# Optimization experiments

Measured on AMD Instinct MI355X. Metric: run time of the kernel, lower is better.

The kernel has to match this reference:

```python
import math
import jax, jax.numpy as jnp
from jax import lax

D_MODEL = 2048
BATCH = 4
SEQ = 4096
DEPTH = 1
DEC_BATCH = 8
DEC_SEQ = 64
PAST_LEN = 1024

CHUNK = 64
A_HEADS = 8
A_DK = 128
A_DV = 128
A_QK = A_HEADS * A_DK
A_WIDTH = A_HEADS * A_DV
B_HEADS = 8
B_DH = 64
B_DV = 2 * B_DH
B_QK = B_HEADS * 2 * B_DH
B_WIDTH = B_HEADS * B_DV
MIX_WIDTH = A_WIDTH + B_WIDTH
IN_SPLITS = [A_QK, 2 * A_QK, 2 * A_QK + A_WIDTH, 2 * A_QK + 2 * A_WIDTH,
             2 * A_QK + 2 * A_WIDTH + B_QK, 2 * A_QK + 2 * A_WIDTH + 2 * B_QK]
IN_COLS = 2 * A_QK + 2 * A_WIDTH + 2 * B_QK + B_WIDTH
Q_BLOCK = 128
PEER_HEADS = 8
N_KEYS = 128
N_EXPERTS = N_KEYS * N_KEYS
PEER_TOPK = 16
PEER_DQ = 256
PEER_DHALF = PEER_DQ // 2
TOKEN_BLOCK = 128
LN_EPS = 1e-5
RMS_EPS = 1e-5
DEEPNORM_ALPHA = (2.0 * DEPTH) ** 0.25
DEEPNORM_BETA = (8.0 * DEPTH) ** -0.25


def layer_norm(x, g, b):
    xf = x.astype(jnp.float32)
    mu = jnp.mean(xf, axis=-1, keepdims=True)
    var = jnp.mean(jnp.square(xf - mu), axis=-1, keepdims=True)
    return ((xf - mu) * lax.rsqrt(var + LN_EPS)).astype(x.dtype) * g + b


def rms_norm(x, g):
    xf = x.astype(jnp.float32)
    return (xf * lax.rsqrt(jnp.mean(xf * xf, axis=-1, keepdims=True) + RMS_EPS)) * g


def hgrn2_recurrence(q, k, log_f, v, s0):
    bsz, length, h, _ = q.shape
    dv = v.shape[-1]
    c = min(CHUNK, length)
    n = length // c

    def chunks(t):
        return jnp.moveaxis(t.astype(jnp.float32).reshape(bsz, n, c, h, t.shape[-1]), 1, 0)

    causal = jnp.tril(jnp.ones((c, c), dtype=bool))[None, :, :, None, None]

    def step(s, inp):
        qc, kc, lfc, vc = inp
        b = jnp.cumsum(lfc, axis=1)
        decay = jnp.exp(jnp.where(causal, b[:, :, None] - b[:, None, :], -jnp.inf))
        scores = jnp.einsum('bthk,bshk,btshk->bhts', qc, kc, decay)
        o = (jnp.einsum('bhts,bshv->bthv', scores, vc)
             + jnp.einsum('bthk,bhkv->bthv', qc * jnp.exp(b), s))
        b_end = b[:, -1]
        s_new = (jnp.exp(b_end)[..., None] * s
                 + jnp.einsum('bshk,bshv->bhkv', kc * jnp.exp(b_end[:, None] - b), vc))
        return s_new, o

    s_fin, o = lax.scan(step, s0.astype(jnp.float32),
                        (chunks(q), chunks(k), chunks(log_f), chunks(v)))
    return jnp.moveaxis(o, 0, 1).reshape(bsz, length, h, dv), s_fin


def diff_attend(q, k, v, qpos, kpos, lam):
    slopes = 2.0 ** (-8.0 * jnp.arange(1, B_HEADS + 1, dtype=jnp.float32) / B_HEADS)
    s = jnp.einsum('bthmd,bshmd->bhmts', q, k).astype(jnp.float32) * (B_DH ** -0.5)
    dist = jnp.abs(qpos[:, None] - kpos[None, :]).astype(jnp.float32)
    visible = (kpos[None, :] // CHUNK) <= (qpos[:, None] // CHUNK)
    bias = jnp.where(visible[None], -slopes[:, None, None] * dist[None], -jnp.inf)
    p = jax.nn.softmax(s + bias[None, :, None], axis=-1)
    w = p[:, :, 0] - lam * p[:, :, 1]
    return jnp.einsum('bhts,bshv->bthv', w.astype(v.dtype), v)


def diff_attention_prompt(q, k, v, lam):
    bsz, length = q.shape[0], q.shape[1]
    nq = length // Q_BLOCK
    qb = jnp.moveaxis(q.reshape(bsz, nq, Q_BLOCK, B_HEADS, 2, B_DH), 1, 0)
    kpos = jnp.arange(length)

    def block(args):
        qi, i = args
        qpos = i * Q_BLOCK + jnp.arange(Q_BLOCK)
        return diff_attend(qi, k, v, qpos, kpos, lam)

    out = lax.map(block, (qb, jnp.arange(nq)))
    return jnp.moveaxis(out, 0, 1).reshape(bsz, length, B_HEADS, B_DV)


def peer(x, wq, sub_keys, u, v):
    bsz, length, d = x.shape
    n = bsz * length
    pad = (-n) % TOKEN_BLOCK
    xb = jnp.pad(x.reshape(n, d), ((0, pad), (0, 0))).reshape(-1, TOKEN_BLOCK, d)

    def block(xt):
        q = (xt @ wq).reshape(TOKEN_BLOCK, PEER_HEADS, 2, PEER_DHALF)
        s = jnp.einsum('thcd,hckd->thck', q, sub_keys).astype(jnp.float32)
        sv, si = lax.top_k(s, PEER_TOPK)
        cand = (sv[:, :, 0, :, None] + sv[:, :, 1, None, :]).reshape(TOKEN_BLOCK, PEER_HEADS, -1)
        cid = (si[:, :, 0, :, None] * N_KEYS + si[:, :, 1, None, :]).reshape(TOKEN_BLOCK, PEER_HEADS, -1)
        cv, ci = lax.top_k(cand, PEER_TOPK)
        eidx = jnp.take_along_axis(cid, ci, axis=-1)
        g = jax.nn.softmax(cv, axis=-1)
        act = jax.nn.gelu(jnp.einsum('thkd,td->thk', u[eidx], xt).astype(jnp.float32), approximate=False)
        return jnp.einsum('thk,thkd->td', (g * act).astype(xt.dtype), v[eidx])

    y = lax.map(block, xb).reshape(-1, d)[:n]
    return y.reshape(bsz, length, d)


def trunk_layer(x, past_k, past_v, s0, lb, lam, lam_init, w_in, a_norm_g, b_norm_g, w_out,
                ln1_g, ln1_b, peer_wq, peer_sub_keys, peer_u, peer_v, ln2_g, ln2_b):
    bsz, length, _ = x.shape
    qa, fa, ia, ga, qb, kb, vb = jnp.split(jnp.einsum('bld,dc->blc', x, w_in), IN_SPLITS, axis=-1)

    f = lb + (1.0 - lb) * jax.nn.sigmoid(fa.astype(jnp.float32))
    a_heads = lambda t, dd: t.reshape(bsz, length, A_HEADS, dd)
    if s0 is None:
        s0 = jnp.zeros((bsz, A_HEADS, A_DK, A_DV), jnp.float32)
    o_a, s_new = hgrn2_recurrence(a_heads(qa, A_DK), a_heads(1.0 - f, A_DK),
                                  a_heads(jnp.log(f), A_DK), a_heads(ia, A_DV), s0)
    o_a = rms_norm(o_a, a_norm_g) * jax.nn.sigmoid(a_heads(ga, A_DV).astype(jnp.float32))

    q = qb.reshape(bsz, length, B_HEADS, 2, B_DH)
    k_new = kb.reshape(bsz, length, B_HEADS, 2 * B_DH)
    v_new = vb.reshape(bsz, length, B_HEADS, B_DV)
    if past_k is None:
        o_b = diff_attention_prompt(q, k_new.reshape(bsz, length, B_HEADS, 2, B_DH), v_new, lam)
    else:
        past = past_k.shape[1]
        k_all = jnp.concatenate([past_k.astype(k_new.dtype), k_new], axis=1)
        v_all = jnp.concatenate([past_v.astype(v_new.dtype), v_new], axis=1)
        qpos = past + jnp.arange(length)
        kpos = jnp.arange(past + length)
        o_b = diff_attend(q, k_all.reshape(bsz, past + length, B_HEADS, 2, B_DH), v_all, qpos, kpos, lam)
    o_b = rms_norm(o_b, b_norm_g) * (1.0 - lam_init)

    merged = jnp.concatenate([o_a.reshape(bsz, length, A_WIDTH),
                              o_b.reshape(bsz, length, B_WIDTH)], axis=-1).astype(x.dtype)
    x = layer_norm(DEEPNORM_ALPHA * x + merged @ w_out, ln1_g, ln1_b)
    x = layer_norm(DEEPNORM_ALPHA * x + peer(x, peer_wq, peer_sub_keys, peer_u, peer_v), ln2_g, ln2_b)
    return x, k_new, v_new, s_new


def setup_inputs(seed: int = 0) -> dict:
    key = jax.random.key(seed)
    ks = jax.random.split(key, 24)
    f32 = jnp.float32
    nrm = lambda k, shape, s: jax.random.normal(k, shape, f32) * s
    beta = DEEPNORM_BETA
    col_scale = jnp.concatenate([jnp.ones((2 * A_QK,), f32), jnp.full((A_WIDTH,), beta, f32),
                                 jnp.ones((A_WIDTH + 2 * B_QK,), f32), jnp.full((B_WIDTH,), beta, f32)])
    return {
        "x_prompt": nrm(ks[0], (BATCH, SEQ, D_MODEL), 1.0),
        "x_sample": nrm(ks[1], (DEC_BATCH, DEC_SEQ, D_MODEL), 1.0),
        "cache_k": nrm(ks[2], (DEPTH, DEC_BATCH, PAST_LEN, B_HEADS, 2 * B_DH), 1.0),
        "cache_v": nrm(ks[3], (DEPTH, DEC_BATCH, PAST_LEN, B_HEADS, B_DV), 0.5),
        "state_hgrn": nrm(ks[4], (DEPTH, DEC_BATCH, A_HEADS, A_DK, A_DV), 0.5),
        "w_in": nrm(ks[5], (DEPTH, D_MODEL, IN_COLS), D_MODEL ** -0.5) * col_scale,
        "hgrn_lb": nrm(ks[6], (DEPTH + 1, A_QK), 0.1),
        "hgrn_norm_g": 1.0 + nrm(ks[7], (DEPTH, A_DV), 0.02),
        "diff_lq1": nrm(ks[8], (DEPTH, B_DH), 0.1),
        "diff_lk1": nrm(ks[9], (DEPTH, B_DH), 0.1),
        "diff_lq2": nrm(ks[10], (DEPTH, B_DH), 0.1),
        "diff_lk2": nrm(ks[11], (DEPTH, B_DH), 0.1),
        "diff_norm_g": 1.0 + nrm(ks[12], (DEPTH, B_DV), 0.02),
        "w_out": nrm(ks[13], (DEPTH, MIX_WIDTH, D_MODEL), beta * MIX_WIDTH ** -0.5),
        "ln1_g": 1.0 + nrm(ks[14], (DEPTH, D_MODEL), 0.02),
        "ln1_b": nrm(ks[15], (DEPTH, D_MODEL), 0.02),
        "peer_wq": nrm(ks[16], (DEPTH, D_MODEL, PEER_HEADS * PEER_DQ), D_MODEL ** -0.5),
        "peer_sub_keys": nrm(ks[17], (DEPTH, PEER_HEADS, 2, N_KEYS, PEER_DHALF), PEER_DHALF ** -0.5),
        "peer_u": nrm(ks[18], (DEPTH, N_EXPERTS, D_MODEL), D_MODEL ** -0.5),
        "peer_v": nrm(ks[19], (DEPTH, N_EXPERTS, D_MODEL), beta * PEER_HEADS ** -0.5),
        "ln2_g": 1.0 + nrm(ks[20], (DEPTH, D_MODEL), 0.02),
        "ln2_b": nrm(ks[21], (DEPTH, D_MODEL), 0.02),
    }


def reference(x_prompt, x_sample, cache_k, cache_v, state_hgrn, w_in, hgrn_lb, hgrn_norm_g,
              diff_lq1, diff_lk1, diff_lq2, diff_lk2, diff_norm_g, w_out, ln1_g, ln1_b,
              peer_wq, peer_sub_keys, peer_u, peer_v, ln2_g, ln2_b):
    lower_bounds = jnp.cumsum(jax.nn.softmax(hgrn_lb.astype(jnp.float32), axis=0), axis=0)
    y_p, y_s = x_prompt, x_sample
    kp_l, vp_l, sp_l, ks_l, vs_l, ss_l = [], [], [], [], [], []
    for l in range(DEPTH):
        lam_init = 0.8 - 0.6 * math.exp(-0.3 * l)
        lam = (jnp.exp(jnp.sum(diff_lq1[l].astype(jnp.float32) * diff_lk1[l].astype(jnp.float32)))
               - jnp.exp(jnp.sum(diff_lq2[l].astype(jnp.float32) * diff_lk2[l].astype(jnp.float32)))
               + lam_init)
        shared = (lower_bounds[l], lam, lam_init, w_in[l], hgrn_norm_g[l], diff_norm_g[l], w_out[l],
                  ln1_g[l], ln1_b[l], peer_wq[l], peer_sub_keys[l], peer_u[l], peer_v[l], ln2_g[l], ln2_b[l])
        y_p, kp, vp, sp = trunk_layer(y_p, None, None, None, *shared)
        y_s, kn, vn, sn = trunk_layer(y_s, cache_k[l], cache_v[l], state_hgrn[l], *shared)
        kp_l.append(kp); vp_l.append(vp); sp_l.append(sp)
        ks_l.append(kn); vs_l.append(vn); ss_l.append(sn)
    return (y_p, y_s, jnp.stack(kp_l), jnp.stack(vp_l), jnp.stack(sp_l),
            jnp.stack(ks_l), jnp.stack(vs_l), jnp.stack(ss_l))
```

## Files before the change

kernel.hip:

```cpp
#include <hip/hip_runtime.h>
#include <hip/hip_cooperative_groups.h>
#include <stdint.h>
#include <cstdio>
namespace cg = cooperative_groups;

typedef unsigned short bf16_t;
typedef short bf16x8 __attribute__((ext_vector_type(8)));
typedef float f32x4 __attribute__((ext_vector_type(4)));
typedef unsigned u32x4 __attribute__((ext_vector_type(4)));
typedef unsigned u32x2 __attribute__((ext_vector_type(2)));

#define NTOK 16896
#define NPTOK 16384
#define LDS_BYTES 65536

#define OUT_Y   0
#define OUT_KP  34603008
#define OUT_VP  51380224
#define OUT_SP  68157440
#define OUT_KS  68681728
#define OUT_VS  69206016
#define OUT_SS  69730304

constexpr size_t SZ_XB     = (size_t)NTOK * 2048 * 2;
// ... 97 lines not shown
}

__device__ void phase0(const Params& p, char* lds) {
  int tid_o = threadIdx.x; asm volatile("" : "+v"(tid_o)); const int tid = tid_o, bid = blockIdx.x;
  const size_t gtid = (size_t)bid * 256 + tid, gsz = (size_t)gridDim.x * 256;
  if (bid == 0) {
    if (tid < 64) {
      float a = p.lq1[tid] * p.lk1[tid], b = p.lq2[tid] * p.lk2[tid];
      a = wave_sum(a); b = wave_sum(b);
      if (tid == 0) ((float*)(p.ws + OFF_CTR))[16] = expf(a) - expf(b) + 0.2f;
    }
    float* LB = (float*)(p.ws + OFF_LB);
    for (int k = tid; k < 1024; k += 256) {
      float a0 = p.hgrn_lb[k], a1 = p.hgrn_lb[1024 + k];
      LB[k] = 1.0f / (1.0f + expf(a1 - a0));
    }
  }
  {
    bf16_t* XB = (bf16_t*)(p.ws + OFF_XB);
    const size_t nch = (size_t)NTOK * 2048 / 8;
    for (size_t c = gtid; c < nch; c += gsz) {
      size_t e = c * 8;
      const float* src = (e < (size_t)NPTOK * 2048) ? (p.x_prompt + e) : (p.x_sample + (e - (size_t)NPTOK * 2048));
      conv8(src, XB + e);
    }
  }
  {
    bf16_t* KS = (bf16_t*)(p.ws + OFF_KS);
    for (size_t c = gtid; c < (size_t)1048576; c += gsz) {
      int d8 = c & 15, h = (c >> 4) & 7, s = (c >> 7) & 1023, b = (int)(c >> 17);
      conv8(p.cache_k + c * 8, KS + ((size_t)((b * 8 + h) * 1088 + s) * 128 + d8 * 8));
    }
  }
  {
    bf16_t* VTS = (bf16_t*)(p.ws + OFF_VTS);
    for (size_t i = gtid; i < (size_t)2097152; i += gsz) {
      int vc = i & 127, s4 = (i >> 7) & 255, h = (i >> 15) & 7, b = (int)(i >> 18);
      const float* src = p.cache_v + ((size_t)(b * 1024 + s4 * 4) * 8 + h) * 128 + vc;
      float v0 = src[0], v1 = src[1024], v2 = src[2048], v3 = src[3072];
      u32x2 o = {pk_bf16(v0, v1), pk_bf16(v2, v3)};
      *(u32x2*)(VTS + ((size_t)((b * 8 + h) * 128 + vc) * 1088 + s4 * 4)) = o;
    }
  }
  {
    bf16_t* SKB = (bf16_t*)(p.ws + OFF_SKB);
    for (size_t c = gtid; c < (size_t)32768; c += gsz) conv8(p.subk + c * 8, SKB + c * 8);
  }
  transpose_conv(p.w_in, (bf16_t*)(p.ws + OFF_WINT), 2048, 7168, lds);
  transpose_conv(p.w_out, (bf16_t*)(p.ws + OFF_WOUTT), 2048, 2048, lds);
  transpose_conv(p.wq, (bf16_t*)(p.ws + OFF_WQT), 2048, 2048, lds);
}

template <bool SWAP>
__device__ __forceinline__ void gemm_compute_tile(const char* cur, int aoff, int boff, int sw, int fq, f32x4 (&acc)[4][4]) {
#pragma unroll
  for (int ks = 0; ks < 2; ++ks) {
    bf16x8 af[4], bfr[4];
    const int ch = ((ks * 4 + fq) ^ sw) << 4;
#pragma unroll
    for (int m = 0; m < 4; ++m) af[m] = *(const bf16x8*)(cur + aoff + m * 2048 + ch);
#pragma unroll
    for (int n = 0; n < 4; ++n) bfr[n] = *(const bf16x8*)(cur + boff + n * 2048 + ch);
#pragma unroll
    for (int m = 0; m < 4; ++m)
#pragma unroll
      for (int n = 0; n < 4; ++n)
        acc[m][n] = SWAP ? mfma16(bfr[n], af[m], acc[m][n]) : mfma16(af[m], bfr[n], acc[m][n]);
  }
}

template <bool SWAP>
__device__ __forceinline__ void gemm_mainloop(const bf16_t* A, const bf16_t* B,
                                              int row0, int col0, int K, char* lds, f32x4 (&acc)[4][4]) {
  int tid_o = threadIdx.x; asm volatile("" : "+v"(tid_o)); const int tid = tid_o, lane = tid & 63, wave = tid >> 6;
  const int wm = wave >> 1, wn = wave & 1, fr = lane & 15, fq = lane >> 4;
  const int lrow = tid >> 3, lc = tid & 7;
  const int cl = lc ^ (lrow & 7);
  const bf16_t* ga = A + (size_t)(row0 + lrow) * K + cl * 8;
  const bf16_t* gb = B + (size_t)(col0 + lrow) * K + cl * 8;
  const int loff = tid * 16;
#define G_STAGE(BUF, KT) { _Pragma("unroll") for (int i = 0; i < 4; ++i) { \
      __builtin_amdgcn_global_load_lds((const unsigned*)(ga + (size_t)i * 32 * K + (KT) * 64), (unsigned*)((BUF) + loff + i * 4096), 16, 0, 0); \
      __builtin_amdgcn_global_load_lds((const unsigned*)(gb + (size_t)i * 32 * K + (KT) * 64), (unsigned*)((BUF) + 16384 + loff + i * 4096), 16, 0, 0); } }
  const int nkt = K >> 6;
  G_STAGE(lds, 0);
  __syncthreads();
  const int aoff = (wm * 64 + fr) * 128, boff = 16384 + (wn * 64 + fr) * 128;
  const int sw = fr & 7;
  for (int kt = 0; kt < nkt; ++kt) {
    char* cur = lds + (kt & 1) * 32768;
    char* nxt = lds + ((kt + 1) & 1) * 32768;
    if (kt + 1 < nkt) G_STAGE(nxt, kt + 1);
    gemm_compute_tile<SWAP>(cur, aoff, boff, sw, fq, acc);
    __syncthreads();
  }
#undef G_STAGE
}

template <int MT, bool SWAP>
__device__ __forceinline__ void gemm_mainloop_big(const bf16_t* A, const bf16_t* B,
                                                  int row0, int col0, int K, char* lds, f32x4 (&acc)[MT][4]) {
  int tid_o = threadIdx.x; asm volatile("" : "+v"(tid_o)); const int tid = tid_o, lane = tid & 63, wave = tid >> 6;
  const int wm = wave >> 1, wn = wave & 1, fr = lane & 15, fq = lane >> 4;
  const int lrow = tid >> 3, lc = tid & 7;
  const int cl = lc ^ (lrow & 7);
  const bf16_t* ga = A + (size_t)(row0 + lrow) * K + cl * 8;
  const bf16_t* gb = B + (size_t)(col0 + lrow) * K + cl * 8;
  const int loff = tid * 16;
  const int nkt = K >> 6;
  constexpr int BOFF = MT * 32 * 128;
  const int aoff = (wm * (MT * 16) + fr) * 128, boff = BOFF + (wn * 64 + fr) * 128;
  const int sw = fr & 7;
  for (int kt = 0; kt < nkt; ++kt) {
#pragma unroll
    for (int i = 0; i < MT; ++i)
      __builtin_amdgcn_global_load_lds((const unsigned*)(ga + (size_t)i * 32 * K + kt * 64), (unsigned*)(lds + loff + i * 4096), 16, 0, 0);
#pragma unroll
    for (int i = 0; i < 4; ++i)
      __builtin_amdgcn_global_load_lds((const unsigned*)(gb + (size_t)i * 32 * K + kt * 64), (unsigned*)(lds + BOFF + loff + i * 4096), 16, 0, 0);
    __syncthreads();
#pragma unroll
    for (int ks = 0; ks < 2; ++ks) {
      bf16x8 af[MT], bfr[4];
      const int ch = ((ks * 4 + fq) ^ sw) << 4;
#pragma unroll
      for (int m = 0; m < MT; ++m) af[m] = *(const bf16x8*)(lds + aoff + m * 2048 + ch);
#pragma unroll
      for (int n = 0; n < 4; ++n) bfr[n] = *(const bf16x8*)(lds + boff + n * 2048 + ch);
#pragma unroll
      for (int m = 0; m < MT; ++m)
#pragma unroll
        for (int n = 0; n < 4; ++n)
          acc[m][n] = SWAP ? mfma16(bfr[n], af[m], acc[m][n]) : mfma16(af[m], bfr[n], acc[m][n]);
    }
    __syncthreads();
  }
}

template <bool SWAP>
__device__ void gemm1_tile(const Params& p, int mt, int nt, char* lds) {
  f32x4 acc[8][4];
#pragma unroll
  for (int m = 0; m < 8; ++m)
#pragma unroll
    for (int n = 0; n < 4; ++n) acc[m][n] = (f32x4){0.f, 0.f, 0.f, 0.f};
  gemm_mainloop_big<8, SWAP>((const bf16_t*)(p.ws + OFF_XB), (const bf16_t*)(p.ws + OFF_WINT), mt * 256, nt * 128, 2048, lds, acc);
  int tidv = threadIdx.x; asm volatile("" : "+v"(tidv));
  const int tid = tidv, lane = tid & 63, wave = tid >> 6;
  const int wm = wave >> 1, wn = wave & 1, fr = lane & 15, fq = lane >> 4;
  const int seg = nt >> 3, h = nt & 7;
  const bool samp = (mt * 256 >= NPTOK);
  if (SWAP) {
    const float* LB = (const float*)(p.ws + OFF_LB);
#pragma unroll
    for (int m = 0; m < 8; ++m) {
      const int tok = mt * 256 + wm * 128 + m * 16 + fr;
#pragma unroll
      for (int n = 0; n < 4; ++n) {
        const int cl = wn * 64 + n * 16 + fq * 4;
        const int kidx = h * 128 + cl;
        f32x4 v = acc[m][n];
        if (seg == 0) {
          u32x2 o = {pk_bf16(v.x, v.y), pk_bf16(v.z, v.w)};
          *(u32x2*)((bf16_t*)(p.ws + OFF_QA) + (size_t)tok * 1024 + kidx) = o;
        } else if (seg == 1) {
          f32x4 lb = *(const f32x4*)(LB + kidx);
          f32x4 o;
          o.x = lb.x + (1.f - lb.x) / (1.f + __expf(-v.x));
          o.y = lb.y + (1.f - lb.y) / (1.f + __expf(-v.y));
          o.z = lb.z + (1.f - lb.z) / (1.f + __expf(-v.z));
          o.w = lb.w + (1.f - lb.w) / (1.f + __expf(-v.w));
          *(f32x4*)((float*)(p.ws + OFF_LOGF) + (size_t)tok * 1024 + kidx) = o;
        } else if (seg == 3) {
          float s0 = 1.f / (1.f + __expf(-v.x)), s1 = 1.f / (1.f + __expf(-v.y));
          float s2 = 1.f / (1.f + __expf(-v.z)), s3 = 1.f / (1.f + __expf(-v.w));
          u32x2 o = {pk_bf16(s0, s1), pk_bf16(s2, s3)};
          *(u32x2*)((bf16_t*)(p.ws + OFF_GA) + (size_t)tok * 1024 + kidx) = o;
        } else if (seg == 4) {
          const float sc = 0.18033688011112042f;
          u32x2 o = {pk_bf16(v.x * sc, v.y * sc), pk_bf16(v.z * sc, v.w * sc)};
          *(u32x2*)((bf16_t*)(p.ws + OFF_QB) + (size_t)tok * 1024 + kidx) = o;
        } else {
          u32x2 o = {pk_bf16(v.x, v.y), pk_bf16(v.z, v.w)};
          if (!samp) {
            *(f32x4*)(p.out + OUT_KP + (size_t)tok * 1024 + kidx) = v;
            const int b = tok >> 12, t = tok & 4095;
            *(u32x2*)((bf16_t*)(p.ws + OFF_KP) + ((size_t)((b * 8 + h) * 4096 + t) * 128 + cl)) = o;
          } else {
            const int ts = tok - NPTOK;
            *(f32x4*)(p.out + OUT_KS + (size_t)ts * 1024 + kidx) = v;
            const int b = ts >> 6, t = ts & 63;
            *(u32x2*)((bf16_t*)(p.ws + OFF_KS) + ((size_t)((b * 8 + h) * 1088 + 1024 + t) * 128 + cl)) = o;
          }
        }
      }
    }
  } else {
#pragma unroll
    for (int m = 0; m < 8; ++m) {
      const int tok0 = mt * 256 + wm * 128 + m * 16 + fq * 4;
#pragma unroll
      for (int n = 0; n < 4; ++n) {
        const int cl = wn * 64 + n * 16 + fr;
        f32x4 v = acc[m][n];
        u32x2 o = {pk_bf16(v.x, v.y), pk_bf16(v.z, v.w)};
        if (seg == 2) {
          bf16_t* IAT = (bf16_t*)(p.ws + OFF_IAT);
          if (!samp) {
            const int b = tok0 >> 12, t = tok0 & 4095;
            *(u32x2*)(IAT + ((size_t)((b * 8 + h) * 128 + cl) * 4096 + t)) = o;
          } else {
            const int ts = tok0 - NPTOK, b = ts >> 6, t = ts & 63;
            *(u32x2*)(IAT + (size_t)32 * 128 * 4096 + ((size_t)((b * 8 + h) * 128 + cl) * 64 + t)) = o;
          }
        } else {
          if (!samp) {
            float* ov = p.out + OUT_VP + (size_t)tok0 * 1024 + h * 128 + cl;
            ov[0] = v.x; ov[1024] = v.y; ov[2048] = v.z; ov[3072] = v.w;
            const int b = tok0 >> 12, t = tok0 & 4095;
            *(u32x2*)((bf16_t*)(p.ws + OFF_VTP) + ((size_t)((b * 8 + h) * 128 + cl) * 4096 + t)) = o;
          } else {
            const int ts = tok0 - NPTOK, b = ts >> 6, t = ts & 63;
            float* ov = p.out + OUT_VS + (size_t)ts * 1024 + h * 128 + cl;
            ov[0] = v.x; ov[1024] = v.y; ov[2048] = v.z; ov[3072] = v.w;
            *(u32x2*)((bf16_t*)(p.ws + OFF_VTS) + ((size_t)((b * 8 + h) * 128 + cl) * 1088 + 1024 + t)) = o;
          }
        }
      }
    }
  }
}

__device__ void phase1(const Params& p, char* lds) {
  const int xcd = blockIdx.x & 7, lb = blockIdx.x >> 3, nbx = gridDim.x >> 3;
  const int nM = NTOK / 256, nNx = 7;
  for (int li = lb; li < nM * nNx; li += nbx) {
    const int mt = li / nNx, nt = (li % nNx) * 8 + xcd;
    const int seg = nt >> 3;
    if (seg == 2 || seg == 6) gemm1_tile<false>(p, mt, nt, lds);
    else gemm1_tile<true>(p, mt, nt, lds);
  }
}

template <int MODE, int MT>
__device__ void gemm23_tile(const Params& p, int row0, int nt, char* lds) {
  const bf16_t* A = (const bf16_t*)(p.ws + (MODE == 0 ? OFF_MERGED : OFF_X1B));
  const bf16_t* B = (const bf16_t*)(p.ws + (MODE == 0 ? OFF_WOUTT : OFF_WQT));
  f32x4 acc[MT][4];
#pragma unroll
  for (int m = 0; m < MT; ++m)
#pragma unroll
    for (int n = 0; n < 4; ++n) acc[m][n] = (f32x4){0.f, 0.f, 0.f, 0.f};
  if (MT == 4) gemm_mainloop<true>(A, B, row0, nt * 128, 2048, lds, (f32x4(&)[4][4])acc);
  else gemm_mainloop_big<MT, true>(A, B, row0, nt * 128, 2048, lds, acc);
  int tid_o = threadIdx.x; asm volatile("" : "+v"(tid_o)); const int tid = tid_o, lane = tid & 63, wave = tid >> 6;
  const int wm = wave >> 1, wn = wave & 1, fr = lane & 15, fq = lane >> 4;
#pragma unroll
  for (int m = 0; m < MT; ++m) {
    const int tok = row0 + wm * (MT * 16) + m * 16 + fr;
#pragma unroll
    for (int n = 0; n < 4; ++n) {
      const int col = nt * 128 + wn * 64 + n * 16 + fq * 4;
      f32x4 v = acc[m][n];
      if (MODE == 0) {
        const float* xin = (tok < NPTOK) ? (p.x_prompt + (size_t)tok * 2048) : (p.x_sample + (size_t)(tok - NPTOK) * 2048);
        f32x4 xv = *(const f32x4*)(xin + col);
        const float al = 1.189207115002721f;
        u32x2 o = {pk_bf16(al * xv.x + v.x, al * xv.y + v.y), pk_bf16(al * xv.z + v.z, al * xv.w + v.w)};
        *(u32x2*)((bf16_t*)(p.ws + OFF_X1B) + (size_t)tok * 2048 + col) = o;
      } else {
        u32x2 o = {pk_bf16(v.x, v.y), pk_bf16(v.z, v.w)};
        *(u32x2*)((bf16_t*)(p.ws + OFF_QP) + (size_t)tok * 2048 + col) = o;
      }
    }
  }
}

template <int MODE>
__device__ void gemm23(const Params& p, char* lds) {
  const int xcd = blockIdx.x & 7, lb = blockIdx.x >> 3, nbx = gridDim.x >> 3;
  for (int li = lb; li < 64 * 2; li += nbx) gemm23_tile<MODE, 8>(p, (li >> 1) * 256, (li & 1) * 8 + xcd, lds);
  for (int li = lb; li < 4 * 2; li += nbx) gemm23_tile<MODE, 4>(p, NPTOK + (li >> 1) * 128, (li & 1) * 8 + xcd, lds);
}

__device__ void hgrn_item(const Params& p, int kind, int b, int h, char* lds, int mode, int c0) {
  int tid_o = threadIdx.x; asm volatile("" : "+v"(tid_o)); const int tid = tid_o, lane = tid & 63, w = tid >> 6, fr = lane & 15, fq = lane >> 4;
  const int tokbase = kind == 0 ? b * 4096 : NPTOK + b * 64;
  const int c_begin = mode == 0 ? 0 : c0, nch = mode == 0 ? (kind == 0 ? 64 : 1) : c0 + 1;
  u32x2* LSb = (u32x2*)(p.ws + OFF_LS) + ((size_t)((b * 8 + h) * 64 + c0) * 16) * 256 + tid;
  const bf16_t* IATb = (const bf16_t*)(p.ws + OFF_IAT) +
      (kind == 0 ? (size_t)((b * 8 + h) * 128) * 4096 : (size_t)32 * 128 * 4096 + (size_t)((b * 8 + h) * 128) * 64);
  const int iat_stride = kind == 0 ? 4096 : 64;
  const float* LOGF = (const float*)(p.ws + OFF_LOGF);
  const bf16_t* QA = (const bf16_t*)(p.ws + OFF_QA);
  const bf16_t* GA = (const bf16_t*)(p.ws + OFF_GA);
  bf16_t* MERGED = (bf16_t*)(p.ws + OFF_MERGED);

  f32x4 S[8][2];
  if (mode == 2) {
#pragma unroll
    for (int kt = 0; kt < 8; ++kt)
#pragma unroll
      for (int vv = 0; vv < 2; ++vv) {
        u32x2 t = LSb[(kt * 2 + vv) * 256];
        S[kt][vv] = (f32x4){bflo(t.x), bfhi(t.x), bflo(t.y), bfhi(t.y)};
      }
// ... 136 lines not shown
#pragma unroll
      for (int vv = 0; vv < 2; ++vv)
        sf[vv] = mk8(pk_bf16(S[2 * ks][vv].x, S[2 * ks][vv].y), pk_bf16(S[2 * ks][vv].z, S[2 * ks][vv].w),
                     pk_bf16(S[2 * ks + 1][vv].x, S[2 * ks + 1][vv].y), pk_bf16(S[2 * ks + 1][vv].z, S[2 * ks + 1][vv].w));
#pragma unroll
      for (int tt = 0; tt < 4; ++tt) {
        const int t = 16 * tt + fr;
        const int c0 = 4 * ks + (fq >> 1), c1 = 4 * ks + 2 + (fq >> 1);
        u32x2 q0 = *(const u32x2*)(L + t * 256 + ((c0 ^ (t & 15)) << 4) + ((fq & 1) << 3));
        u32x2 q1 = *(const u32x2*)(L + t * 256 + ((c1 ^ (t & 15)) << 4) + ((fq & 1) << 3));
        bf16x8 qp = mk8(q0, q1);
#pragma unroll
        for (int vv = 0; vv < 2; ++vv) O[vv][tt] = mfma16(sf[vv], qp, O[vv][tt]);
      }
    }
    }
    __syncthreads();
#pragma unroll
    for (int ss = 0; ss < 2; ++ss) {
      bf16x8 vf[2];
#pragma unroll
      for (int vv = 0; vv < 2; ++vv) vf[vv] = vfr[ss][vv];
      if (mode != 1) {
#pragma unroll
      for (int tt = 0; tt < 4; ++tt) {
        const int t = 16 * tt + fr;
        bf16x8 pf = *(const bf16x8*)(L + 49152 + t * 128 + (((4 * ss + fq) ^ (t & 7)) << 4));
#pragma unroll
        for (int vv = 0; vv < 2; ++vv) O[vv][tt] = mfma16(vf[vv], pf, O[vv][tt]);
      }
      }
      if (mode != 2) {
#pragma unroll
      for (int kt = 0; kt < 8; ++kt) {
        const int r = 16 * kt + fr;
        bf16x8 kf = *(const bf16x8*)(L + 32768 + r * 128 + (((4 * ss + fq) ^ (r & 7)) << 4));
#pragma unroll
        for (int vv = 0; vv < 2; ++vv) S[kt][vv] = mfma16(kf, vf[vv], S[kt][vv]);
      }
      }
    }
    if (mode != 2) {
#pragma unroll
    for (int kt = 0; kt < 8; ++kt) {
      f32x4 d = *(const f32x4*)(Dl + 16 * kt + 4 * fq);
#pragma unroll
      for (int vv = 0; vv < 2; ++vv) { S[kt][vv].x *= d.x; S[kt][vv].y *= d.y; S[kt][vv].z *= d.z; S[kt][vv].w *= d.w; }
    }
    }
    if (mode == 1 && tid < 128) ((float*)(p.ws + OFF_DBUF))[(size_t)((b * 8 + h) * 64 + c) * 128 + tid] = Dl[tid];
    if (mode != 1) {
#pragma unroll
    for (int tt = 0; tt < 4; ++tt) {
      float ss = 0.f;
#pragma unroll
      for (int vv = 0; vv < 2; ++vv) ss += O[vv][tt].x * O[vv][tt].x + O[vv][tt].y * O[vv][tt].y + O[vv][tt].z * O[vv][tt].z + O[vv][tt].w * O[vv][tt].w;
      ss += __shfl_xor(ss, 16);
      ss += __shfl_xor(ss, 32);
      if (fq == 0) part[w * 64 + 16 * tt + fr] = ss;
    }
    __syncthreads();
#pragma unroll
    for (int tt = 0; tt < 4; ++tt) {
      const int t = 16 * tt + fr;
      const float tot = part[t] + part[64 + t] + part[128 + t] + part[192 + t];
      const float r = rsqrtf(tot * (1.f / 128.f) + 1e-5f);
      const size_t tok = (size_t)(tok0 + t);
#pragma unroll
      for (int vv = 0; vv < 2; ++vv) {
        const int v0 = h * 128 + 32 * w + 16 * vv + 4 * fq;
        u32x2 gt = *(const u32x2*)(GA + tok * 1024 + v0);
        float o0 = O[vv][tt].x * r * gn[vv].x * bflo(gt.x);
        float o1 = O[vv][tt].y * r * gn[vv].y * bfhi(gt.x);
        float o2 = O[vv][tt].z * r * gn[vv].z * bflo(gt.y);
        float o3 = O[vv][tt].w * r * gn[vv].w * bfhi(gt.y);
        u32x2 ov = {pk_bf16(o0, o1), pk_bf16(o2, o3)};
        *(u32x2*)(MERGED + tok * 2048 + v0) = ov;
      }
    }
    }
    __syncthreads();
  }
  if (mode == 1) {
#pragma unroll
    for (int kt = 0; kt < 8; ++kt)
#pragma unroll
      for (int vv = 0; vv < 2; ++vv) {
        u32x2 t = {pk_bf16(S[kt][vv].x, S[kt][vv].y), pk_bf16(S[kt][vv].z, S[kt][vv].w)};
        LSb[(kt * 2 + vv) * 256] = t;
      }
    return;
  }
  if (mode == 2) return;
  int zq = 0; asm volatile("" : "+v"(zq));
  float* so = p.out + (kind == 0 ? OUT_SP : OUT_SS) + (size_t)((b * 8 + h) * 128) * 128 + (4 * fq) * 128 + 32 * w + fr + zq;
#pragma unroll
  for (int kt = 0; kt < 8; ++kt)
#pragma unroll
    for (int vv = 0; vv < 2; ++vv)
#pragma unroll
      for (int j = 0; j < 4; ++j) so[(16 * kt + j) * 128 + 16 * vv] = S[kt][vv][j];
}


__device__ void hgrn_scan_item(const Params& p, int chain, int kt) {
  int tid_o = threadIdx.x; asm volatile("" : "+v"(tid_o)); const int tid = tid_o, lane = tid & 63, w = tid >> 6, fr = lane & 15, fq = lane >> 4;
  u32x2* LS = (u32x2*)(p.ws + OFF_LS) + ((size_t)(chain * 64) * 16 + kt * 2) * 256 + tid;
  const float* DB = (const float*)(p.ws + OFF_DBUF) + (size_t)(chain * 64) * 128 + 16 * kt + 4 * fq;
  f32x4 S0 = {0.f, 0.f, 0.f, 0.f}, S1 = {0.f, 0.f, 0.f, 0.f};
#pragma unroll 1
  for (int c8 = 0; c8 < 64; c8 += 8) {
    u32x2 l0[8], l1[8];
    f32x4 d[8];
#pragma unroll
    for (int i = 0; i < 8; ++i) {
      l0[i] = LS[(size_t)(c8 + i) * 16 * 256];
      l1[i] = LS[(size_t)(c8 + i) * 16 * 256 + 256];
      d[i] = *(const f32x4*)(DB + (c8 + i) * 128);
    }
#pragma unroll
    for (int i = 0; i < 8; ++i) {
      u32x2 o0 = {pk_bf16(S0.x, S0.y), pk_bf16(S0.z, S0.w)}, o1 = {pk_bf16(S1.x, S1.y), pk_bf16(S1.z, S1.w)};
      LS[(size_t)(c8 + i) * 16 * 256] = o0; LS[(size_t)(c8 + i) * 16 * 256 + 256] = o1;
      S0.x = d[i].x * S0.x + bflo(l0[i].x); S0.y = d[i].y * S0.y + bfhi(l0[i].x); S0.z = d[i].z * S0.z + bflo(l0[i].y); S0.w = d[i].w * S0.w + bfhi(l0[i].y);
      S1.x = d[i].x * S1.x + bflo(l1[i].x); S1.y = d[i].y * S1.y + bfhi(l1[i].x); S1.z = d[i].z * S1.z + bflo(l1[i].y); S1.w = d[i].w * S1.w + bfhi(l1[i].y);
    }
  }
  float* so = p.out + OUT_SP + (size_t)(chain * 128) * 128 + (size_t)(16 * kt + 4 * fq) * 128 + 32 * w + fr;
  so[0] = S0.x; so[128] = S0.y; so[256] = S0.z; so[384] = S0.w;
  so[16] = S1.x; so[128 + 16] = S1.y; so[256 + 16] = S1.z; so[384 + 16] = S1.w;
}

__device__ void attn_item(const Params& p, int kind, int bh, int qt, char* lds) {
  int tid_o = threadIdx.x; asm volatile("" : "+v"(tid_o)); const int tid = tid_o, lane = tid & 63, w = tid >> 6, fr = lane & 15, fq = lane >> 4;
  const int b = bh >> 3, h = bh & 7;
  const int nkt = kind == 0 ? qt + 1 : 17;
  const int tok0 = kind == 0 ? b * 4096 + qt * 64 : NPTOK + b * 64;
  const int qpos0 = kind == 0 ? qt * 64 : 1024;
  const bf16_t* Kb = kind == 0 ? (const bf16_t*)(p.ws + OFF_KP) + (size_t)bh * 4096 * 128
                               : (const bf16_t*)(p.ws + OFF_KS) + (size_t)bh * 1088 * 128;
  const bf16_t* Vb = kind == 0 ? (const bf16_t*)(p.ws + OFF_VTP) + (size_t)bh * 128 * 4096
                               : (const bf16_t*)(p.ws + OFF_VTS) + (size_t)bh * 128 * 1088;
  const int vstride = kind == 0 ? 4096 : 1088;
  const float slope2 = exp2f(-(float)(h + 1)) * 1.4426950408889634f;

  const int tok = tok0 + 16 * w + fr;
  bf16x8 qf[4];
  {
    const bf16_t* qp = (const bf16_t*)(p.ws + OFF_QB) + (size_t)tok * 1024 + h * 128;
#pragma unroll
    for (int ks = 0; ks < 4; ++ks) qf[ks] = *(const bf16x8*)(qp + 32 * ks + 8 * fq);
  }
  const float qposf = (float)(qpos0 + 16 * w + fr);
  f32x4 O0[8], O1[8];
#pragma unroll
  for (int i = 0; i < 8; ++i) { O0[i] = (f32x4){0.f, 0.f, 0.f, 0.f}; O1[i] = (f32x4){0.f, 0.f, 0.f, 0.f}; }
  float mx[2] = {-1e30f, -1e30f}, ls[2] = {0.f, 0.f};

  u32x4 rk[4], rv[4];
  {
    const int kkey = tid >> 4, kc = tid & 15, vrow = tid >> 3, vc = tid & 7;
    const int kt = nkt - 1;
#pragma unroll
    for (int i = 0; i < 4; ++i) {
      rk[i] = *(const u32x4*)(Kb + (size_t)(kt * 64 + kkey + 16 * i) * 128 + kc * 8);
      rv[i] = *(const u32x4*)(Vb + (size_t)(vrow + 32 * i) * vstride + kt * 64 + vc * 8);
    }
#pragma unroll
    for (int i = 0; i < 4; ++i) {
      const int key = kkey + 16 * i;
      *(u32x4*)(lds + key * 256 + ((kc ^ (key & 15)) << 4)) = rk[i];
      const int r = vrow + 32 * i;
      *(u32x4*)(lds + 16384 + r * 128 + ((vc ^ ((r >> 1) & 7)) << 4)) = rv[i];
    }
    if (nkt > 1) {
#pragma unroll
      for (int i = 0; i < 4; ++i) {
        rk[i] = *(const u32x4*)(Kb + (size_t)((kt - 1) * 64 + kkey + 16 * i) * 128 + kc * 8);
        rv[i] = *(const u32x4*)(Vb + (size_t)(vrow + 32 * i) * vstride + (kt - 1) * 64 + vc * 8);
      }
    }
    __syncthreads();
  }
  for (int it = 0; it < nkt; ++it) {
    int zz = 0; asm volatile("" : "+v"(zz));
    int tidv = threadIdx.x; asm volatile("" : "+v"(tidv));
    const int tid = tidv, lane = tid & 63, w = tid >> 6, fr = lane & 15, fq = lane >> 4;
    const int kkey = tid >> 4, kc = tid & 15, vrow = tid >> 3, vc = tid & 7;
    const int kt = nkt - 1 - it;
    char* L = lds + zz + (it & 1) * 32768;
    char* Ln = lds + zz + ((it + 1) & 1) * 32768;
    if (it + 1 < nkt) {
#pragma unroll
      for (int i = 0; i < 4; ++i) {
        const int key = kkey + 16 * i;
        *(u32x4*)(Ln + key * 256 + ((kc ^ (key & 15)) << 4)) = rk[i];
        const int r = vrow + 32 * i;
        *(u32x4*)(Ln + 16384 + r * 128 + ((vc ^ ((r >> 1) & 7)) << 4)) = rv[i];
      }
    }
    if (it + 2 < nkt) {
#pragma unroll
      for (int i = 0; i < 4; ++i) {
        rk[i] = *(const u32x4*)(Kb + (size_t)((kt - 2) * 64 + zz + kkey + 16 * i) * 128 + kc * 8);
        rv[i] = *(const u32x4*)(Vb + (size_t)(vrow + 32 * i) * vstride + (kt - 2) * 64 + zz + vc * 8);
      }
    }
    const float kposf = (float)(kt * 64 + 4 * fq) - qposf;
    bf16x8 pf[2][2];
    bool live[2];
#pragma unroll
    for (int m = 0; m < 2; ++m) {
      f32x4 s[4];
#pragma unroll
      for (int k16 = 0; k16 < 4; ++k16) {
        s[k16] = (f32x4){0.f, 0.f, 0.f, 0.f};
        const int key = 16 * k16 + fr;
#pragma unroll
        for (int ks2 = 0; ks2 < 2; ++ks2) {
          bf16x8 kf = *(const bf16x8*)(L + key * 256 + (((8 * m + 4 * ks2 + fq) ^ (key & 15)) << 4));
          s[k16] = mfma16(kf, qf[2 * m + ks2], s[k16]);
        }
      }
      float tmax = -1e30f;
#pragma unroll
      for (int k16 = 0; k16 < 4; ++k16)
#pragma unroll
        for (int j = 0; j < 4; ++j) {
          const float d = kposf + (float)(16 * k16 + j);
          const float v = s[k16][j] - slope2 * fabsf(d);
          s[k16][j] = v;
          tmax = fmaxf(tmax, v);
        }
      tmax = fmaxf(tmax, __shfl_xor(tmax, 16));
      tmax = fmaxf(tmax, __shfl_xor(tmax, 32));
      live[m] = !__all(tmax - mx[m] < -40.f);
      if (live[m]) {
        const float mnew = fmaxf(mx[m], tmax);
        const float alpha = __builtin_amdgcn_exp2f(mx[m] - mnew);
        mx[m] = mnew;
        float psum = 0.f;
#pragma unroll
        for (int k16 = 0; k16 < 4; ++k16)
#pragma unroll
          for (int j = 0; j < 4; ++j) { const float e = __builtin_amdgcn_exp2f(s[k16][j] - mnew); s[k16][j] = e; psum += e; }
        ls[m] = ls[m] * alpha + psum;
        if (m == 0) {
#pragma unroll
          for (int i = 0; i < 8; ++i) { O0[i].x *= alpha; O0[i].y *= alpha; O0[i].z *= alpha; O0[i].w *= alpha; }
        } else {
#pragma unroll
          for (int i = 0; i < 8; ++i) { O1[i].x *= alpha; O1[i].y *= alpha; O1[i].z *= alpha; O1[i].w *= alpha; }
        }
#pragma unroll
        for (int ks = 0; ks < 2; ++ks)
          pf[m][ks] = mk8(pk_bf16(s[2 * ks].x, s[2 * ks].y), pk_bf16(s[2 * ks].z, s[2 * ks].w),
                          pk_bf16(s[2 * ks + 1].x, s[2 * ks + 1].y), pk_bf16(s[2 * ks + 1].z, s[2 * ks + 1].w));
      } else {
#pragma unroll
        for (int ks = 0; ks < 2; ++ks) pf[m][ks] = mk8(0u, 0u, 0u, 0u);
      }
    }
    if (live[0] || live[1]) {
#pragma unroll
      for (int vt = 0; vt < 8; ++vt) {
        const int r = 16 * vt + fr;
        const int rs = (r >> 1) & 7;
#pragma unroll
        for (int ks = 0; ks < 2; ++ks) {
          const int u0 = 8 * ks + fq, u1 = 8 * ks + 4 + fq;
          u32x2 a0 = *(const u32x2*)(L + 16384 + r * 128 + (((u0 >> 1) ^ rs) << 4) + ((u0 & 1) << 3));
          u32x2 a1 = *(const u32x2*)(L + 16384 + r * 128 + (((u1 >> 1) ^ rs) << 4) + ((u1 & 1) << 3));
          bf16x8 vf = mk8(a0, a1);
          O0[vt] = mfma16(vf, pf[0][ks], O0[vt]);
          O1[vt] = mfma16(vf, pf[1][ks], O1[vt]);
        }
      }
    }
    __syncthreads();
  }
  float l0 = ls[0], l1 = ls[1];
  l0 += __shfl_xor(l0, 16); l0 += __shfl_xor(l0, 32);
  l1 += __shfl_xor(l1, 16); l1 += __shfl_xor(l1, 32);
  const float lam = ((const float*)(p.ws + OFF_CTR))[16];
  const float i0 = 1.f / l0, i1 = lam / l1;
  float ssq = 0.f;
#pragma unroll
  for (int vt = 0; vt < 8; ++vt) {
#pragma unroll
    for (int j = 0; j < 4; ++j) {
      const float o = O0[vt][j] * i0 - O1[vt][j] * i1;
      O0[vt][j] = o;
      ssq += o * o;
    }
  }
  ssq += __shfl_xor(ssq, 16);
  ssq += __shfl_xor(ssq, 32);
  const float r = rsqrtf(ssq * (1.f / 128.f) + 1e-5f) * 0.8f;
  bf16_t* mo = (bf16_t*)(p.ws + OFF_MERGED) + (size_t)tok * 2048 + 1024 + h * 128;
#pragma unroll
  for (int vt = 0; vt < 8; ++vt) {
    f32x4 g = *(const f32x4*)(p.diff_g + 16 * vt + 4 * fq);
    u32x2 ov = {pk_bf16(O0[vt].x * r * g.x, O0[vt].y * r * g.y), pk_bf16(O0[vt].z * r * g.z, O0[vt].w * r * g.w)};
    *(u32x2*)(mo + 16 * vt + 4 * fq) = ov;
  }
}


__device__ void quant_item(const Params& p, int item) {
  int tid_o = threadIdx.x; asm volatile("" : "+v"(tid_o)); const int tid = tid_o, lane = tid & 63, w = tid >> 6;
  unsigned char* U8 = (unsigned char*)(p.ws + OFF_UB);
  float* SCL = (float*)(p.ws + OFF_SCL);
  for (int rr = 0; rr < 16; ++rr) {
    const int row = item * 64 + rr * 4 + w;
    const float* srow = row < 16384 ? p.pu + (size_t)row * 2048 : p.pv + (size_t)(row - 16384) * 2048;
    f32x4 v[8];
    float am = 0.f;
#pragma unroll
    for (int i = 0; i < 8; ++i) {
      v[i] = *(const f32x4*)(srow + 256 * i + lane * 4);
      am = fmaxf(fmaxf(am, fmaxf(fabsf(v[i].x), fabsf(v[i].y))), fmaxf(fabsf(v[i].z), fabsf(v[i].w)));
    }
#pragma unroll
    for (int o = 32; o >= 1; o >>= 1) am = fmaxf(am, __shfl_xor(am, o));
    const float sc = am > 0.f ? 224.f / am : 1.f;
    unsigned char* drow = U8 + (size_t)row * 2048;
#pragma unroll
    for (int i = 0; i < 8; ++i) {
      int pk = __builtin_amdgcn_cvt_pk_fp8_f32(v[i].x * sc, v[i].y * sc, 0, false);
      pk = __builtin_amdgcn_cvt_pk_fp8_f32(v[i].z * sc, v[i].w * sc, pk, true);
      *(int*)(drow + 256 * i + lane * 4) = pk;
    }
    if (lane == 0) SCL[row] = am > 0.f ? am * (1.f / 224.f) : 1.f;
  }
}

__device__ void phase2(const Params& p, char* lds, int rep, int par) {
  unsigned* ctr = (unsigned*)(p.ws + OFF_CTR) + rep;
  int* sitem = (int*)lds;
  const int nA = par ? 2048 : 0;
  for (;;) {
    __syncthreads();
    if (threadIdx.x == 0) *sitem = (int)atomicAdd(ctr, 1u);
    __syncthreads();
    int item = *sitem;
    __syncthreads();
    if (item >= nA + 2208) break;
    if (item < nA) { hgrn_item(p, 0, (item & 31) >> 3, item & 7, lds, 1, item >> 5); continue; }
    item -= nA;
    if (item < 96) {
      const int kind = item < 32 ? 0 : 1, ii = item < 32 ? item : item - 32;
      if (kind == 0 && par) continue;
      hgrn_item(p, kind, ii >> 3, ii & 7, lds, 0, 0);
    } else {
      const int kind = item < 160 ? 1 : 0, j = item - 160;
      attn_item(p, kind, kind ? item - 96 : (j & 31), kind ? 0 : 63 - (j >> 5), lds);
    }
  }
}

__device__ void phase2b(const Params& p) {
  for (int item = blockIdx.x; item < 256; item += gridDim.x) hgrn_scan_item(p, item >> 3, item & 7);
}

__device__ void phase2c(const Params& p, char* lds) {
  for (int item = blockIdx.x; item < 2048; item += gridDim.x) {
    __syncthreads();
    hgrn_item(p, 0, (item & 31) >> 3, item & 7, lds, 2, item >> 5);
  }
}

__device__ void phase4(const Params& p) {
  int tid_o = threadIdx.x; asm volatile("" : "+v"(tid_o)); const int tid = tid_o, lane = tid & 63, w = tid >> 6;
  bf16_t* X1B = (bf16_t*)(p.ws + OFF_X1B);
  for (int row = blockIdx.x * 4 + w; row < NTOK; row += gridDim.x * 4) {
    bf16_t* xr = X1B + (size_t)row * 2048;
    float v[4][8];
    float s = 0.f;
#pragma unroll
    for (int i = 0; i < 4; ++i) {
      u32x4 t = *(const u32x4*)(xr + 512 * i + lane * 8);
      v[i][0] = bflo(t.x); v[i][1] = bfhi(t.x); v[i][2] = bflo(t.y); v[i][3] = bfhi(t.y);
      v[i][4] = bflo(t.z); v[i][5] = bfhi(t.z); v[i][6] = bflo(t.w); v[i][7] = bfhi(t.w);
#pragma unroll
      for (int e = 0; e < 8; ++e) s += v[i][e];
    }
    s = wave_sum(s);
    const float mean = s * (1.f / 2048.f);
    float q = 0.f;
#pragma unroll
    for (int i = 0; i < 4; ++i)
#pragma unroll
      for (int e = 0; e < 8; ++e) { const float d = v[i][e] - mean; q += d * d; }
    q = wave_sum(q);
    const float rs = rsqrtf(q * (1.f / 2048.f) + 1e-5f);
#pragma unroll
    for (int i = 0; i < 4; ++i) {
      const int col = 512 * i + lane * 8;
      f32x4 g0 = *(const f32x4*)(p.ln1_g + col), g1 = *(const f32x4*)(p.ln1_g + col + 4);
      f32x4 b0 = *(const f32x4*)(p.ln1_b + col), b1 = *(const f32x4*)(p.ln1_b + col + 4);
      u32x4 o;
      o.x = pk_bf16((v[i][0] - mean) * rs * g0.x + b0.x, (v[i][1] - mean) * rs * g0.y + b0.y);
      o.y = pk_bf16((v[i][2] - mean) * rs * g0.z + b0.z, (v[i][3] - mean) * rs * g0.w + b0.w);
      o.z = pk_bf16((v[i][4] - mean) * rs * g1.x + b1.x, (v[i][5] - mean) * rs * g1.y + b1.y);
      o.w = pk_bf16((v[i][6] - mean) * rs * g1.z + b1.z, (v[i][7] - mean) * rs * g1.w + b1.w);
      *(u32x4*)(xr + col) = o;
    }
  }
}

__device__ __forceinline__ unsigned f2key(float f) {
  unsigned b = __float_as_uint(f);
  return (b & 0x80000000u) ? ~b : (b | 0x80000000u);
}
__device__ __forceinline__ float key2f(unsigned k) {
  unsigned b = (k & 0x80000000u) ? (k & 0x7fffffffu) : ~k;
  return __uint_as_float(b);
}

__device__ __forceinline__ unsigned row_allmax(unsigned x) {
  x = max(x, (unsigned)__builtin_amdgcn_update_dpp(0, (int)x, 0x121, 0xF, 0xF, false));
  x = max(x, (unsigned)__builtin_amdgcn_update_dpp(0, (int)x, 0x122, 0xF, 0xF, false));
  x = max(x, (unsigned)__builtin_amdgcn_update_dpp(0, (int)x, 0x124, 0xF, 0xF, false));
  x = max(x, (unsigned)__builtin_amdgcn_update_dpp(0, (int)x, 0x128, 0xF, 0xF, false));
  return x;
}
__device__ __forceinline__ float row_allsum(float x) {
  x += __int_as_float(__builtin_amdgcn_update_dpp(0, __float_as_int(x), 0x121, 0xF, 0xF, false));
  x += __int_as_float(__builtin_amdgcn_update_dpp(0, __float_as_int(x), 0x122, 0xF, 0xF, false));
  x += __int_as_float(__builtin_amdgcn_update_dpp(0, __float_as_int(x), 0x124, 0xF, 0xF, false));
  x += __int_as_float(__builtin_amdgcn_update_dpp(0, __float_as_int(x), 0x128, 0xF, 0xF, false));
  return x;
// ... 200 lines not shown
        const unsigned char* ur = U8 + (size_t)ee[kk] * 2048 + lane * 16;
        r[kk][0] = *(const u32x4*)ur;
        r[kk][1] = *(const u32x4*)(ur + 1024);
      }
      float dot[UR];
#pragma unroll
      for (int kk = 0; kk < UR; ++kk) dot[kk] = dot16_fp8(r[kk][0], xa[0]) + dot16_fp8(r[kk][1], xa[1]);
#pragma unroll
      for (int o = 32; o >= 1; o >>= 1) {
#pragma unroll
        for (int kk = 0; kk < UR; ++kk) dot[kk] += __shfl_xor(dot[kk], o);
      }
      if (lane < UR && k6 + lane < 32) {
        float a = dot[0]; int e = ee[0];
#pragma unroll
        for (int kk = 1; kk < UR; ++kk) { if (lane == kk) { a = dot[kk]; e = ee[kk]; } }
        const int k = w * 32 + k6 + lane;
        a *= SCL[e];
        const float ge = 0.5f * a * (1.f + erff(a * 0.70710678118654752f));
        wgt[k] = GATE[(size_t)tok * 128 + k] * ge * SCL[16384 + e];
      }
    }
    __syncthreads();
#pragma unroll 1
    for (int j = 0; j < 2; ++j) {
      float acc[16];
#pragma unroll
      for (int q = 0; q < 16; ++q) acc[q] = 0.f;
#pragma unroll 1
      for (int k6 = 0; k6 < 32; k6 += VR) {
        u32x4 r[VR];
        float ww[VR];
#pragma unroll
        for (int kk = 0; kk < VR; ++kk) {
          const int kq = (k6 + kk < 32) ? (k6 + kk) : 31;
          const int k = w * 32 + kq;
          const int e = __builtin_amdgcn_readfirstlane(EIDX[(size_t)tok * 128 + k]);
          ww[kk] = (k6 + kk < 32) ? wgt[k] : 0.f;
          r[kk] = *(const u32x4*)(V8 + (size_t)e * 2048 + 1024 * j + lane * 16);
        }
#pragma unroll
        for (int kk = 0; kk < VR; ++kk) axpy16_fp8(r[kk], ww[kk], acc);
      }
#pragma unroll
      for (int q = 0; q < 4; ++q)
        *(f32x4*)(part + w * 2048 + 1024 * j + 16 * lane + 4 * q) = (f32x4){acc[4 * q], acc[4 * q + 1], acc[4 * q + 2], acc[4 * q + 3]};
    }
    __syncthreads();
    const float al = 1.189207115002721f;
    const u32x4 xt = *(const u32x4*)(xr + tid * 8);
    f32x4 x0 = {bflo(xt.x), bfhi(xt.x), bflo(xt.y), bfhi(xt.y)}, x1 = {bflo(xt.z), bfhi(xt.z), bflo(xt.w), bfhi(xt.w)};
    f32x4 s0 = {0.f, 0.f, 0.f, 0.f}, s1 = {0.f, 0.f, 0.f, 0.f};
#pragma unroll
    for (int ww2 = 0; ww2 < 4; ++ww2) {
      f32x4 a0 = *(const f32x4*)(part + ww2 * 2048 + tid * 8), a1 = *(const f32x4*)(part + ww2 * 2048 + tid * 8 + 4);
      s0.x += a0.x; s0.y += a0.y; s0.z += a0.z; s0.w += a0.w; s1.x += a1.x; s1.y += a1.y; s1.z += a1.z; s1.w += a1.w;
    }
    float val[8] = {al * x0.x + s0.x, al * x0.y + s0.y, al * x0.z + s0.z, al * x0.w + s0.w,
                    al * x1.x + s1.x, al * x1.y + s1.y, al * x1.z + s1.z, al * x1.w + s1.w};
    float s = 0.f;
#pragma unroll
    for (int j = 0; j < 8; ++j) s += val[j];
    s = wave_sum(s);
    if (lane == 0) red[w] = s;
    __syncthreads();
    const float mean = (red[0] + red[1] + red[2] + red[3]) * (1.f / 2048.f);
    float q = 0.f;
#pragma unroll
    for (int j = 0; j < 8; ++j) { const float d = val[j] - mean; q += d * d; }
    q = wave_sum(q);
    if (lane == 0) red[4 + w] = q;
    __syncthreads();
    const float rs = rsqrtf((red[4] + red[5] + red[6] + red[7]) * (1.f / 2048.f) + 1e-5f);
    f32x4 g0 = *(const f32x4*)(p.ln2_g + tid * 8), g1 = *(const f32x4*)(p.ln2_g + tid * 8 + 4);
    f32x4 b0 = *(const f32x4*)(p.ln2_b + tid * 8), b1 = *(const f32x4*)(p.ln2_b + tid * 8 + 4);
    f32x4 o0 = {(val[0] - mean) * rs * g0.x + b0.x, (val[1] - mean) * rs * g0.y + b0.y, (val[2] - mean) * rs * g0.z + b0.z, (val[3] - mean) * rs * g0.w + b0.w};
    f32x4 o1 = {(val[4] - mean) * rs * g1.x + b1.x, (val[5] - mean) * rs * g1.y + b1.y, (val[6] - mean) * rs * g1.z + b1.z, (val[7] - mean) * rs * g1.w + b1.w};
    float* yo = p.out + OUT_Y + (size_t)tok * 2048 + tid * 8;
    *(f32x4*)yo = o0;
    *(f32x4*)(yo + 4) = o1;
  }
}

__device__ __forceinline__ void grid_bar(unsigned* ctr, unsigned target) {
  asm volatile("s_waitcnt vmcnt(0)" ::: "memory");
  __syncthreads();
  if (threadIdx.x == 0) {
    __builtin_amdgcn_fence(__ATOMIC_RELEASE, "agent");
    asm volatile("s_waitcnt vmcnt(0)" ::: "memory");
    __hip_atomic_fetch_add(ctr, 1u, __ATOMIC_RELAXED, __HIP_MEMORY_SCOPE_AGENT);
    while (__hip_atomic_load(ctr, __ATOMIC_RELAXED, __HIP_MEMORY_SCOPE_AGENT) < target) __builtin_amdgcn_s_sleep(2);
    __builtin_amdgcn_fence(__ATOMIC_ACQUIRE, "agent");
    asm volatile("s_waitcnt vmcnt(0)" ::: "memory");
  }
  __syncthreads();
}

__global__ void __launch_bounds__(256, 2) mega(Params p, int ph_lo, int ph_hi, int use_sync) {
  __shared__ __attribute__((aligned(16))) char lds[LDS_BYTES];
  cg::grid_group grid = cg::this_grid();
  unsigned nbar = 0;
#ifndef DUP_PHASE
#define DUP_PHASE -1
#endif
  const int par = (use_sync == 3);
  const int nph = par ? 10 : 8;
  for (int pi = 0; pi < nph; ++pi) {
    const int ph = par ? (pi < 3 ? pi : (pi < 5 ? pi + 5 : pi - 2)) : pi;
    const int reps = (ph == DUP_PHASE) ? 2 : 1;
    for (int rep = 0; rep < reps; ++rep) {
      switch (ph) {
        case 0: phase0(p, lds); break;
        case 1: phase1(p, lds); break;
        case 2: phase2(p, lds, rep, par); break;
        case 8: phase2b(p); break;
        case 9: phase2c(p, lds); break;
        case 3: gemm23<0>(p, lds); break;
        case 4: phase4(p); break;
        case 5: gemm23<1>(p, lds); break;
        case 6: phase6(p, lds); break;
        case 7: phase7(p, lds); break;
      }
      if (pi + 1 < nph || rep + 1 < reps) {
        if (use_sync == 2) grid.sync();
        else grid_bar((unsigned*)(p.ws + 128), (unsigned)gridDim.x * (++nbar));
      }
    }
  }
}

extern "C" void kernel_launch(void* const* d_in, const int* in_sizes, int n_in, void* d_out, int out_size,
                              void* d_ws, size_t ws_size, hipStream_t stream) {
  static int grid_blocks = 0;
  if (!grid_blocks) {
    int dev = 0, cus = 0, per_cu = 0;
    hipGetDevice(&dev);
    hipDeviceGetAttribute(&cus, hipDeviceAttributeMultiprocessorCount, dev);
    hipOccupancyMaxActiveBlocksPerMultiprocessor(&per_cu, mega, 256, 0);
    if (per_cu > 2) per_cu = 2;
    if (per_cu < 1) per_cu = 1;
    grid_blocks = cus * per_cu;
    grid_blocks &= ~7;
  }
  Params p{};
  p.x_prompt = (const float*)d_in[0]; p.x_sample = (const float*)d_in[1]; p.cache_k = (const float*)d_in[2];
  p.cache_v = (const float*)d_in[3]; p.state = (const float*)d_in[4]; p.w_in = (const float*)d_in[5];
  p.hgrn_lb = (const float*)d_in[6]; p.hgrn_g = (const float*)d_in[7]; p.lq1 = (const float*)d_in[8];
  p.lk1 = (const float*)d_in[9]; p.lq2 = (const float*)d_in[10]; p.lk2 = (const float*)d_in[11];
  p.diff_g = (const float*)d_in[12]; p.w_out = (const float*)d_in[13]; p.ln1_g = (const float*)d_in[14];
  p.ln1_b = (const float*)d_in[15]; p.wq = (const float*)d_in[16]; p.subk = (const float*)d_in[17];
  p.pu = (const float*)d_in[18]; p.pv = (const float*)d_in[19]; p.ln2_g = (const float*)d_in[20];
  p.ln2_b = (const float*)d_in[21];
  p.out = (float*)d_out; p.ws = (char*)d_ws;
  hipMemsetAsync(d_ws, 0, 256, stream);
  int lo = 0, hi = 7, us = 3;
  void* args[] = {&p, &lo, &hi, &us};
  hipError_t e = hipLaunchCooperativeKernel((const void*)mega, dim3(grid_blocks), dim3(256), args, 0, stream);
  if (e != hipSuccess) fprintf(stderr, "cooperative launch failed: %s (grid %d)\n", hipGetErrorString(e), grid_blocks);
}
```

Before: 3.359 ms.

## Skip negligible ALiBi key tiles using Cauchy-Schwarz score bound

During the input projection, the key-segment epilogue records, per stream, head and half-key, the maximum squared key norm via atomicMax into workspace. The prompt attention loop, which walks key tiles backward, bounds every remaining score by |q|·max|k| minus the ALiBi distance penalty. It stops early once that bound is more than 40 below the running max for both softmax branches. This cuts the quadratic attention work for distant keys. It costs extra reductions and atomics, and dropping terms near exp(-40) makes the result slightly approximate.

```diff
diff --git a/kernel.hip b/kernel.hip
--- a/kernel.hip
+++ b/kernel.hip
@@ -273,6 +273,21 @@
   const bool samp = (mt * 256 >= NPTOK);
   if (SWAP) {
     const float* LB = (const float*)(p.ws + OFF_LB);
+    if (seg == 5 && !samp) {
+      float nmax = 0.f;
+#pragma unroll
+      for (int m = 0; m < 8; ++m) {
+        float s2 = 0.f;
+#pragma unroll
+        for (int n = 0; n < 4; ++n) s2 += acc[m][n].x * acc[m][n].x + acc[m][n].y * acc[m][n].y + acc[m][n].z * acc[m][n].z + acc[m][n].w * acc[m][n].w;
+        s2 += __shfl_xor(s2, 16);
+        s2 += __shfl_xor(s2, 32);
+        nmax = fmaxf(nmax, s2);
+      }
+#pragma unroll
+      for (int o = 8; o >= 1; o >>= 1) nmax = fmaxf(nmax, __shfl_xor(nmax, o));
+      if (lane == 0) atomicMax((unsigned*)(p.ws + 256) + ((mt * 256) >> 12) * 16 + h * 2 + wn, __float_as_uint(nmax));
+    }
 #pragma unroll
     for (int m = 0; m < 8; ++m) {
       const int tok = mt * 256 + wm * 128 + m * 16 + fr;
@@ -715,6 +730,19 @@
     for (int ks = 0; ks < 4; ++ks) qf[ks] = *(const bf16x8*)(qp + 32 * ks + 8 * fq);
   }
   const float qposf = (float)(qpos0 + 16 * w + fr);
+  float qk[2];
+#pragma unroll
+  for (int m = 0; m < 2; ++m) {
+    float s2 = 0.f;
+#pragma unroll
+    for (int ks2 = 0; ks2 < 2; ++ks2)
+#pragma unroll
+      for (int e = 0; e < 8; ++e) { const float qv = bf2f((unsigned short)qf[2 * m + ks2][e]); s2 += qv * qv; }
+    s2 += __shfl_xor(s2, 16);
+    s2 += __shfl_xor(s2, 32);
+    const float kmax2 = kind == 0 ? __uint_as_float(((const unsigned*)(p.ws + 256))[b * 16 + h * 2 + m]) : 3.0e38f;
+    qk[m] = sqrtf(s2) * sqrtf(kmax2) * 1.02f;
+  }
   f32x4 O0[8], O1[8];
 #pragma unroll
   for (int i = 0; i < 8; ++i) { O0[i] = (f32x4){0.f, 0.f, 0.f, 0.f}; O1[i] = (f32x4){0.f, 0.f, 0.f, 0.f}; }
@@ -840,7 +868,9 @@
         }
       }
     }
-    __syncthreads();
+    const float dmin = qposf - (float)((kt - 1) * 64 + 63);
+    const bool done = (kind == 0) && (qk[0] - slope2 * dmin - mx[0] < -40.f) && (qk[1] - slope2 * dmin - mx[1] < -40.f);
+    if (__syncthreads_and(done ? 1 : 0)) break;
   }
   float l0 = ls[0], l1 = ls[1];
   l0 += __shfl_xor(l0, 16); l0 += __shfl_xor(l0, 32);
@@ -1347,7 +1377,7 @@
   p.pu = (const float*)d_in[18]; p.pv = (const float*)d_in[19]; p.ln2_g = (const float*)d_in[20];
   p.ln2_b = (const float*)d_in[21];
   p.out = (float*)d_out; p.ws = (char*)d_ws;
-  hipMemsetAsync(d_ws, 0, 256, stream);
+  hipMemsetAsync(d_ws, 0, 512, stream);
   int lo = 0, hi = 7, us = 3;
   void* args[] = {&p, &lo, &hi, &us};
   hipError_t e = hipLaunchCooperativeKernel((const void*)mega, dim3(grid_blocks), dim3(256), args, 0, stream);
```

Result: no change. 3.329 ms (-0.9%).
